# Kernel optimization log

Hardware: AMD Instinct MI355X
Metric: run time of the kernel (lower is better)

The kernel has to match this reference:

```python
import math
import jax, jax.numpy as jnp
from jax import lax

D_MODEL = 1024
BATCH = 4
SEQ = 8192
DEPTH = 4

GRID_W = 64
CTX_LEN = 256
HEAD_DIM = 64
MIX_WIDTH = D_MODEL
N_GROUPS = 4
GROUP_WIDTH = MIX_WIDTH // N_GROUPS
DIFF_HEADS = GROUP_WIDTH // HEAD_DIM
DIFF_QK_DIM = HEAD_DIM // 2
SWA_HEADS = GROUP_WIDTH // HEAD_DIM
SWA_KV_HEADS = 2
SWA_GROUP = SWA_HEADS // SWA_KV_HEADS
SWA_WINDOW = 128
SWA_BLOCK = 128
NA_HEADS = GROUP_WIDTH // HEAD_DIM
NA_ROWS_MAX = 8
NA_COLS = 16
SCONV_CH = GROUP_WIDTH
SCONV_WIDTH = 3
D_FF = 2816
FFN_CONV_WIDTH = 3
Q_BLOCK = 128
ROPE_THETA = 10000.0
EPS = 1e-6
NEG_INF = -1e30

A_Q = DIFF_HEADS * 2 * DIFF_QK_DIM
A_K = A_Q
A_V = DIFF_HEADS * HEAD_DIM
A_COLS = A_Q + A_K + A_V
B_Q = SWA_HEADS * HEAD_DIM
B_KV = SWA_KV_HEADS * HEAD_DIM
B_COLS = B_Q + 2 * B_KV
C_W = NA_HEADS * HEAD_DIM
C_COLS = 3 * C_W
D_COLS = 3 * SCONV_CH
IN_COLS = A_COLS + B_COLS + C_COLS + D_COLS


def rmsnorm(x, w):
    xf = x.astype(jnp.float32)
    y = xf * lax.rsqrt(jnp.mean(xf * xf, axis=-1, keepdims=True) + EPS)
    return (y * w.astype(jnp.float32)).astype(x.dtype)


def modulate(x, shift, scale):
    return x * (1.0 + scale) + shift


def dwconv3(x, w):
    xp = jnp.pad(x, ((0, 0), (1, 1), (0, 0)))
    return xp[:, :-2] * w[0] + xp[:, 1:-1] * w[1] + xp[:, 2:] * w[2]


def axial_rope_angles(n_tokens, dim):
    t = jnp.arange(n_tokens)
    rows = (t // GRID_W).astype(jnp.float32)
    cols = (t % GRID_W).astype(jnp.float32)
    quarter = dim // 4
    freqs = ROPE_THETA ** (-(jnp.arange(quarter, dtype=jnp.float32) / quarter))
    return rows[:, None] * freqs[None], cols[:, None] * freqs[None]


def _rot_half(x, ang):
    cos = jnp.cos(ang).astype(x.dtype)
    sin = jnp.sin(ang).astype(x.dtype)
    x1, x2 = jnp.split(x, 2, axis=-1)
    return jnp.concatenate([x1 * cos - x2 * sin, x2 * cos + x1 * sin], axis=-1)


def apply_axial_rope(x, ang_row, ang_col):
    half = x.shape[-1] // 2
    return jnp.concatenate([_rot_half(x[..., :half], ang_row), _rot_half(x[..., half:], ang_col)], axis=-1)


def merge_heads(o):
    b, h, s, d = o.shape
    return o.transpose(0, 2, 1, 3).reshape(b, s, h * d)


def diff_attention(h_l, h_c, lam_q1, lam_k1, lam_q2, lam_k2, subln_w, layer_idx, ang_row, ang_col, need_ctx):
    f32 = jnp.float32
    lambda_init = 0.8 - 0.6 * math.exp(-0.3 * layer_idx)
    lam = (jnp.exp(jnp.sum(lam_q1.astype(f32) * lam_k1.astype(f32)))
           - jnp.exp(jnp.sum(lam_q2.astype(f32) * lam_k2.astype(f32))) + lambda_init)
    scale = DIFF_QK_DIM ** -0.5

    def qkv(h):
        b, s, _ = h.shape
        q = h[..., :A_Q].reshape(b, s, DIFF_HEADS, 2, DIFF_QK_DIM).transpose(0, 2, 3, 1, 4)
        k = h[..., A_Q:A_Q + A_K].reshape(b, s, DIFF_HEADS, 2, DIFF_QK_DIM).transpose(0, 2, 3, 1, 4)
        v = h[..., A_Q + A_K:].reshape(b, s, DIFF_HEADS, HEAD_DIM).transpose(0, 2, 1, 3)
        return q, k, v

    def attend(q, k, v):
        s = jnp.einsum('bhiqd,bhikd->bhiqk', q, k).astype(f32) * scale
        p = jax.nn.softmax(s, axis=-1)
        w = (p[:, :, 0] - lam * p[:, :, 1]).astype(v.dtype)
        o = jnp.einsum('bhqk,bhkd->bhqd', w, v)
        return rmsnorm(o, subln_w) * (1.0 - lambda_init)

    ql, kl, vl = qkv(h_l)
    qc, kc, vc = qkv(h_c)
    ql = apply_axial_rope(ql, ang_row, ang_col)
    kl = apply_axial_rope(kl, ang_row, ang_col)
    k_all = jnp.concatenate([kl, kc], axis=3)
    v_all = jnp.concatenate([vl, vc], axis=2)
    b, h, _, s, d = ql.shape
    nb = s // Q_BLOCK
    qb = ql.reshape(b, h, 2, nb, Q_BLOCK, d).transpose(3, 0, 1, 2, 4, 5)
    ob = lax.map(lambda q: attend(q, k_all, v_all), qb)
    o_l = merge_heads(ob.transpose(1, 2, 0, 3, 4).reshape(b, h, s, HEAD_DIM))
    o_c = merge_heads(attend(qc, kc, vc)) if need_ctx else None
    return o_l, o_c


def window_gqa(h_l, h_c, sink, ang_row, ang_col, need_ctx):
    f32 = jnp.float32
    scale = HEAD_DIM ** -0.5
    sink_f = sink.astype(f32).reshape(SWA_KV_HEADS, SWA_GROUP)

    def qkv(h):
        b, s, _ = h.shape
        q = h[..., :B_Q].reshape(b, s, SWA_KV_HEADS, SWA_GROUP, HEAD_DIM).transpose(0, 2, 3, 1, 4)
        k = h[..., B_Q:B_Q + B_KV].reshape(b, s, SWA_KV_HEADS, HEAD_DIM).transpose(0, 2, 1, 3)
        v = h[..., B_Q + B_KV:].reshape(b, s, SWA_KV_HEADS, HEAD_DIM).transpose(0, 2, 1, 3)
        return q, k, v

    ql, kl, vl = qkv(h_l)
    qc, kc, vc = qkv(h_c)
    ql = apply_axial_rope(ql, ang_row, ang_col)
    kl = apply_axial_rope(kl, ang_row, ang_col)
    b, _, _, s, d = ql.shape
    n_ctx = kc.shape[2]
    nb = s // SWA_BLOCK
    pad = ((0, 0), (0, 0), (SWA_BLOCK, SWA_BLOCK), (0, 0))
    kp = jnp.pad(kl, pad).reshape(b, SWA_KV_HEADS, nb + 2, SWA_BLOCK, d)
    vp = jnp.pad(vl, pad).reshape(b, SWA_KV_HEADS, nb + 2, SWA_BLOCK, d)
    kband = jnp.concatenate([kp[:, :, 0:nb], kp[:, :, 1:nb + 1], kp[:, :, 2:nb + 2]], axis=3)
    vband = jnp.concatenate([vp[:, :, 0:nb], vp[:, :, 1:nb + 1], vp[:, :, 2:nb + 2]], axis=3)
    qb = ql.reshape(b, SWA_KV_HEADS, SWA_GROUP, nb, SWA_BLOCK, d)
    s_loc = jnp.einsum('bkgnqd,bknjd->bkgnqj', qb, kband).astype(f32) * scale
    blk = jnp.arange(nb)[:, None, None]
    qpos = blk * SWA_BLOCK + jnp.arange(SWA_BLOCK)[None, :, None]
    kpos = blk * SWA_BLOCK - SWA_BLOCK + jnp.arange(3 * SWA_BLOCK)[None, None, :]
    band = (jnp.abs(kpos - qpos) <= SWA_WINDOW) & (kpos >= 0) & (kpos < s)
    s_loc = jnp.where(band, s_loc, NEG_INF)
    s_ctx = jnp.einsum('bkgnqd,bkld->bkgnql', qb, kc).astype(f32) * scale
    s_snk = jnp.broadcast_to(sink_f[None, :, :, None, None, None], s_loc.shape[:-1] + (1,))
    p = jax.nn.softmax(jnp.concatenate([s_loc, s_ctx, s_snk], axis=-1), axis=-1)
    nk = 3 * SWA_BLOCK
    o = (jnp.einsum('bkgnqj,bknjd->bkgnqd', p[..., :nk].astype(vl.dtype), vband)
         + jnp.einsum('bkgnql,bkld->bkgnqd', p[..., nk:nk + n_ctx].astype(vl.dtype), vc))
    o_l = merge_heads(o.reshape(b, SWA_HEADS, s, d))
    o_c = None
    if need_ctx:
        sc = jnp.einsum('bkgqd,bkld->bkgql', qc, kc).astype(f32) * scale
        sc_snk = jnp.broadcast_to(sink_f[None, :, :, None, None], sc.shape[:-1] + (1,))
        pc = jax.nn.softmax(jnp.concatenate([sc, sc_snk], axis=-1), axis=-1)
        oc = jnp.einsum('bkgql,bkld->bkgqd', pc[..., :n_ctx].astype(vc.dtype), vc)
        o_c = merge_heads(oc.reshape(b, SWA_HEADS, n_ctx, d))
    return o_l, o_c


def neighborhood_attention(h_l, h_c, rpb, need_ctx):
    f32 = jnp.float32
    scale = HEAD_DIM ** -0.5

    def qkv(h):
        b, s, _ = h.shape
        q = h[..., :C_W].reshape(b, s, NA_HEADS, HEAD_DIM).transpose(0, 2, 1, 3)
        k = h[..., C_W:2 * C_W].reshape(b, s, NA_HEADS, HEAD_DIM).transpose(0, 2, 1, 3)
        v = h[..., 2 * C_W:].reshape(b, s, NA_HEADS, HEAD_DIM).transpose(0, 2, 1, 3)
        return q, k, v

    ql, kl, vl = qkv(h_l)
    qc, kc, vc = qkv(h_c)
    b, h, s, d = ql.shape
    n_ctx = kc.shape[2]
    rows = s // GRID_W
    kr = min(NA_ROWS_MAX, rows)
    qg = ql.reshape(b, h, rows, GRID_W, d)
    kg = kl.reshape(b, h, rows, GRID_W, d)
    vg = vl.reshape(b, h, rows, GRID_W, d)
    r = jnp.arange(rows)
    row_start = jnp.clip(r - kr // 2, 0, rows - kr)
    key_rows = row_start[:, None] + jnp.arange(kr)[None, :]
    krows = jnp.take(kg, key_rows, axis=2)
    vrows = jnp.take(vg, key_rows, axis=2)
    s_loc = jnp.einsum('bhrqd,bhrjcd->bhrqjc', qg, krows).astype(f32) * scale
    cq = jnp.arange(GRID_W)
    col_start = jnp.clip(cq - NA_COLS // 2, 0, GRID_W - NA_COLS)
    ck = jnp.arange(GRID_W)
    col_mask = (ck[None, :] >= col_start[:, None]) & (ck[None, :] < col_start[:, None] + NA_COLS)
    dr = key_rows - r[:, None]
    dc = jnp.clip(ck[None, :] - cq[:, None], -(NA_COLS - 1), NA_COLS - 1)
    bias = rpb[:, (dr + NA_ROWS_MAX - 1)[:, None, :, None], (dc + NA_COLS - 1)[None, :, None, :]]
    s_loc = jnp.where(col_mask[None, None, None, :, None, :], s_loc + bias[None].astype(f32), NEG_INF)
    s_loc = s_loc.reshape(b, h, rows, GRID_W, kr * GRID_W)
    s_ctx = jnp.einsum('bhrqd,bhld->bhrql', qg, kc).astype(f32) * scale
    p = jax.nn.softmax(jnp.concatenate([s_loc, s_ctx], axis=-1), axis=-1)
    nk = kr * GRID_W
    p_loc = p[..., :nk].reshape(b, h, rows, GRID_W, kr, GRID_W).astype(vl.dtype)
    o = (jnp.einsum('bhrqjc,bhrjcd->bhrqd', p_loc, vrows)
         + jnp.einsum('bhrql,bhld->bhrqd', p[..., nk:].astype(vl.dtype), vc))
    o_l = merge_heads(o.reshape(b, h, s, d))
    o_c = None
    if need_ctx:
        sc = jnp.einsum('bhqd,bhkd->bhqk', qc, kc).astype(f32) * scale
        pc = jax.nn.softmax(sc, axis=-1).astype(vc.dtype)
        o_c = merge_heads(jnp.einsum('bhqk,bhkd->bhqd', pc, vc))
    return o_l, o_c


def short_conv_mixer(h_l, h_c, conv_w, need_ctx):
    def run(h):
        bg = h[..., :SCONV_CH]
        cg = h[..., SCONV_CH:2 * SCONV_CH]
        xi = h[..., 2 * SCONV_CH:]
        return bg * dwconv3(cg * xi, conv_w)
    o_l = run(h_l)
    o_c = run(h_c) if need_ctx else None
    return o_l, o_c


def conv_ffn(h, w_up, conv_w, conv_b, w_down):
    u = dwconv3(h @ w_up, conv_w) + conv_b
    g, v = jnp.split(u, 2, axis=-1)
    return (jax.nn.silu(g) * v) @ w_down


def setup_inputs(seed: int = 0) -> dict:
    key = jax.random.key(seed)
# ... rest of the reference not shown
```

## Files before the change

### kernel.hip

```cpp
#include <hip/hip_runtime.h>
#include <hip/hip_cooperative_groups.h>
#include <cstdio>
#include <cstdint>
namespace cg = cooperative_groups;

#ifndef MK_MULTI
#define MK_MULTI 0
#endif

#ifndef REP_IN
#define REP_IN 1
#endif
#ifndef REP_UP
#define REP_UP 1
#endif
#ifndef REP_A
#define REP_A 1
#endif
#ifndef REP_OD
#define REP_OD 1
#endif
#ifndef REP_P
#define REP_P 1
#endif
// ... 263 lines not shown
            PG8_BAR; PG8_WAIT_L(0); PG8_MMA(1, 0, At, B0); PG8_BAR; PG8_SCHED;
            PG8_STAGE(PG8_SB(1, 1), b3 + hstep, voffB);
            PG8_WAIT_V(6); PG8_BAR; PG8_MMA(1, 1, At, B1); PG8_BAR;
            }
        }
        if constexpr (ALIGN_EPI) { if (wr == 0) PG8_BAR; }
        if constexpr (!Epi::AFTER_DRAIN) { E(acc, cur, wr, wc, fr, fq); S.done(cur); }
        if (!has_next) break;
#pragma unroll
        for (int a = 0; a < 2; ++a)
#pragma unroll
            for (int b = 0; b < 2; ++b)
#pragma unroll
                for (int m = 0; m < 4; ++m)
#pragma unroll
                    for (int n = 0; n < 2; ++n) acc[a][b][m][n] = (f32x4){0.f, 0.f, 0.f, 0.f};
        cur = nxt; cA = nA; cB = nB; ++ui;
        if constexpr (ALIGN_EPI) { if (wr == 1) PG8_BAR; }
    }
    PG8_WAIT_V(0);
    if constexpr (!ALIGN_EPI) { if (wr == 0) PG8_BAR; }
    PG8_BAR;
    if constexpr (Epi::AFTER_DRAIN) { E.fused(acc, cur, wr, wc, fr, fq, lds, wid, lane); S.done(cur); }
#undef PG8_SA
#undef PG8_SB
#undef PG8_STAGE
#undef PG8_LDA
#undef PG8_LDB
#undef PG8_MMA
#undef PG8_WAIT_V
#undef PG8_WAIT_L
#undef PG8_BAR
#undef PG8_SCHED
}
}
#define LAS __attribute__((address_space(3)))
typedef unsigned short bf16_t;
typedef short bf16x8 __attribute__((ext_vector_type(8)));
typedef short s16x4 __attribute__((ext_vector_type(4)));
typedef float f32x4 __attribute__((ext_vector_type(4)));
typedef float f32x16 __attribute__((ext_vector_type(16)));
typedef unsigned u32x4 __attribute__((ext_vector_type(4)));
typedef unsigned u32x2 __attribute__((ext_vector_type(2)));

constexpr int DM = 1024, NB = 4, SEQ = 8192, DEPTH = 4, CTXL = 256;
constexpr int ML = NB * SEQ, MC = NB * CTXL, MT = ML + MC;
constexpr int INC = 2816, DFF = 2816, UPC = 5632;
constexpr int NMX_L = NB * 33, NMX_ALL = NB * 33 + NB * 2;
constexpr float LOG2E = 1.4426950408889634f;

constexpr size_t MiB = 1u << 20;
constexpr size_t WS_MOD = 1 * MiB;
constexpr size_t WS_MODP = 2 * MiB;
constexpr size_t WS_TAB = 10 * MiB;
constexpr size_t WS_XC = 11 * MiB;
constexpr size_t WS_W = 16 * MiB;
constexpr size_t W_LAYER = 24 * MiB, W_OUT_OFF = (size_t)2816 * 1024 * 2, W_UP_OFF = W_OUT_OFF + (size_t)1024 * 1024 * 2, W_DN_OFF = W_UP_OFF + (size_t)5632 * 1024 * 2;
constexpr size_t WS_XN = 112 * MiB;
constexpr size_t WS_O = 182 * MiB;
constexpr size_t WS_H = 248 * MiB;
constexpr size_t WS_END = WS_H + (size_t)MT * 2816 * 2;
static_assert(W_DN_OFF + (size_t)1024 * 2816 * 2 <= W_LAYER, "weights per layer");
static_assert(WS_XN + (size_t)NMX_ALL * 256 * 1024 * 2 <= WS_O && WS_O + (size_t)MT * 1024 * 2 <= WS_H && WS_END <= 512 * MiB, "ws map");

constexpr int RING_BYTES = 135168;
constexpr int LDS_BYTES = 147456;

__device__ __forceinline__ unsigned pkbf(float lo, float hi) { unsigned r; asm volatile("v_cvt_pk_bf16_f32 %0, %1, %2" : "=v"(r) : "v"(lo), "v"(hi)); return r; }
__device__ __forceinline__ float bflo(unsigned w) { return __uint_as_float(w << 16); }
__device__ __forceinline__ float bfhi(unsigned w) { return __uint_as_float(w & 0xffff0000u); }
__device__ __forceinline__ float wave_sum(float v, int lane) {
#pragma unroll
    for (int o = 1; o < 64; o <<= 1) v += __int_as_float(__builtin_amdgcn_ds_bpermute((lane ^ o) << 2, __float_as_int(v)));
    return v;
}
__device__ __forceinline__ float xhalf_max(float v) { auto rr = __builtin_amdgcn_permlane32_swap(__float_as_uint(v), __float_as_uint(v), false, false); return fmaxf(__uint_as_float(rr[0]), __uint_as_float(rr[1])); }
__device__ __forceinline__ float xhalf_sum(float v) { auto rr = __builtin_amdgcn_permlane32_swap(__float_as_uint(v), __float_as_uint(v), false, false); return __uint_as_float(rr[0]) + __uint_as_float(rr[1]); }

namespace att {
constexpr int KP = 144, VP = 136;
constexpr int L_KS = 0, L_VT = 64 * KP, L_RPB = L_VT + 64 * VP, L_END = L_RPB + 2048;
__device__ __forceinline__ int crow(int r, int h) { return (r & 3) + 8 * (r >> 2) + 4 * h; }

struct TileRegs { u32x4 k, v; };
__device__ __forceinline__ void tile_gload(TileRegs& R, const bf16_t* H, int krow, int kcol, int vcol, int tid) {
    const int key = tid >> 3, ch = tid & 7;
    const bf16_t* p = H + (size_t)(krow + key) * INC;
    R.k = *(const u32x4*)(p + kcol + 8 * ch); R.v = *(const u32x4*)(p + vcol + 8 * ch);
}
__device__ __forceinline__ void tile_swrite(const TileRegs& R, LAS unsigned char* lds, int tid) {
    const int key = tid >> 3, ch = tid & 7;
    *(LAS u32x4*)(lds + L_KS + key * KP + ch * 16) = R.k;
    LAS unsigned short* vt = (LAS unsigned short*)(lds + L_VT);
#pragma unroll
    for (int j = 0; j < 4; ++j) { const unsigned w = R.v[j]; vt[(8 * ch + 2 * j) * (VP / 2) + key] = (unsigned short)(w & 0xffffu); vt[(8 * ch + 2 * j + 1) * (VP / 2) + key] = (unsigned short)(w >> 16); }
}
template <int KS0, int NKS>
__device__ __forceinline__ f32x16 qk_block(const LAS unsigned char* lds, int kb, int r32, int hh, const bf16x8 (&qf)[4]) {
    f32x16 s = {0.f, 0.f, 0.f, 0.f, 0.f, 0.f, 0.f, 0.f, 0.f, 0.f, 0.f, 0.f, 0.f, 0.f, 0.f, 0.f};
#pragma unroll
    for (int ks = KS0; ks < KS0 + NKS; ++ks) {
        const bf16x8 kf = *(const LAS bf16x8*)(lds + L_KS + (kb * 32 + r32) * KP + ks * 32 + hh * 16);
        s = __builtin_amdgcn_mfma_f32_32x32x16_bf16(kf, qf[ks], s, 0, 0, 0);
    }
    return s;
}
__device__ __forceinline__ void softmax_pv(f32x16 (&s)[2], float& m, float& l, f32x16 (&O)[2], const LAS unsigned char* lds, int r32, int hh) {
    float mx = s[0][0];
#pragma unroll
    for (int r = 1; r < 16; ++r) mx = fmaxf(mx, s[0][r]);
#pragma unroll
    for (int r = 0; r < 16; ++r) mx = fmaxf(mx, s[1][r]);
    mx = xhalf_max(mx);
    __builtin_amdgcn_sched_barrier(0);
    const float mn = fmaxf(m, mx);
    const float alpha = __builtin_amdgcn_exp2f(m - mn);
    m = mn; l *= alpha;
#pragma unroll
    for (int r = 0; r < 16; ++r) { O[0][r] *= alpha; O[1][r] *= alpha; }
    float ps = 0.f;
#pragma unroll
    for (int kb = 0; kb < 2; ++kb)
#pragma unroll
        for (int r = 0; r < 16; ++r) { const float p = __builtin_amdgcn_exp2f(s[kb][r] - mn); s[kb][r] = p; ps += p; }
    l += ps;
    __builtin_amdgcn_sched_barrier(0);
#pragma unroll
    for (int kb = 0; kb < 2; ++kb)
#pragma unroll
        for (int sk = 0; sk < 2; ++sk) {
            __builtin_amdgcn_sched_barrier(0);
            u32x4 pw; pw.x = pkbf(s[kb][8 * sk + 0], s[kb][8 * sk + 1]); pw.y = pkbf(s[kb][8 * sk + 2], s[kb][8 * sk + 3]);
            pw.z = pkbf(s[kb][8 * sk + 4], s[kb][8 * sk + 5]); pw.w = pkbf(s[kb][8 * sk + 6], s[kb][8 * sk + 7]);
            const bf16x8 pf = __builtin_bit_cast(bf16x8, pw);
#pragma unroll
            for (int dvb = 0; dvb < 2; ++dvb) {
                const LAS unsigned char* a = lds + L_VT + (dvb * 32 + r32) * VP + (kb * 32 + 16 * sk + 4 * hh) * 2;
                const s16x4 lo = *(const LAS s16x4*)a, hi = *(const LAS s16x4*)(a + 16);
                const bf16x8 vf = {lo[0], lo[1], lo[2], lo[3], hi[0], hi[1], hi[2], hi[3]};
                O[dvb] = __builtin_amdgcn_mfma_f32_32x32x16_bf16(vf, pf, O[dvb], 0, 0, 0);
            }
        }
}
__device__ __forceinline__ void store_o(const f32x16 (&o)[2], bf16_t* orow, int hh) {
#pragma unroll
    for (int dvb = 0; dvb < 2; ++dvb)
#pragma unroll
        for (int g = 0; g < 4; ++g) {
            u32x2 w; w.x = pkbf(o[dvb][4 * g], o[dvb][4 * g + 1]); w.y = pkbf(o[dvb][4 * g + 2], o[dvb][4 * g + 3]);
            *(u32x2*)(orow + dvb * 32 + 8 * g + 4 * hh) = w;
        }
}

template <bool CTXQ>
__device__ __forceinline__ void unit_A(LAS unsigned char* lds, const bf16_t* H, bf16_t* Ob, int b, int h, int qb, float lam, float ofac, const float* subw) {
    const int tid = pg8_ltid(), lane = tid & 63, r32 = lane & 31, hh = lane >> 5, wid = tid >> 6;
    const int qrow = CTXQ ? (ML + b * CTXL + wid * 32 + r32) : (b * SEQ + qb * 256 + wid * 32 + r32);
    const int qcol = h * 64, kcol = 256 + h * 64, vcol = 512 + h * 64;
    bf16x8 qf[4];
#pragma unroll
    for (int ks = 0; ks < 4; ++ks) qf[ks] = *(const bf16x8*)(H + (size_t)qrow * INC + qcol + 16 * ks + 8 * hh);
    const int NT = CTXQ ? 4 : 132;
    f32x16 O1[2], O2[2];
#pragma unroll
    for (int r = 0; r < 16; ++r) { O1[0][r] = 0.f; O1[1][r] = 0.f; O2[0][r] = 0.f; O2[1][r] = 0.f; }
    float m1 = -INFINITY, m2 = -INFINITY, l1 = 0.f, l2 = 0.f;
    TileRegs R;
    tile_gload(R, H, CTXQ ? (ML + b * CTXL) : (b * SEQ), kcol, vcol, tid);
    for (int t = 0; t < NT; ++t) {
        __syncthreads();
        tile_swrite(R, lds, tid);
        __syncthreads();
        if (t + 1 < NT) { const int tn = t + 1; const int krow = CTXQ ? (ML + b * CTXL + 64 * tn) : (tn < 128 ? b * SEQ + 64 * tn : ML + b * CTXL + 64 * (tn - 128)); tile_gload(R, H, krow, kcol, vcol, tid); }
        { f32x16 s[2]; s[0] = qk_block<0, 2>(lds, 0, r32, hh, qf); s[1] = qk_block<0, 2>(lds, 1, r32, hh, qf); softmax_pv(s, m1, l1, O1, lds, r32, hh); }
        __builtin_amdgcn_sched_barrier(0);
        { f32x16 s[2]; s[0] = qk_block<2, 2>(lds, 0, r32, hh, qf); s[1] = qk_block<2, 2>(lds, 1, r32, hh, qf); softmax_pv(s, m2, l2, O2, lds, r32, hh); }
        __builtin_amdgcn_sched_barrier(0);
    }
    l1 = xhalf_sum(l1); l2 = xhalf_sum(l2);
    const float i1 = 1.f / l1, i2 = lam / l2;
    float ss = 0.f;
#pragma unroll
    for (int dvb = 0; dvb < 2; ++dvb)
#pragma unroll
        for (int r = 0; r < 16; ++r) { const float o = O1[dvb][r] * i1 - O2[dvb][r] * i2; O1[dvb][r] = o; ss += o * o; }
    ss = xhalf_sum(ss);
    const float rn = rsqrtf(ss * (1.f / 64.f) + 1e-6f) * ofac;
#pragma unroll
    for (int dvb = 0; dvb < 2; ++dvb)
#pragma unroll
        for (int g = 0; g < 4; ++g) {
            const f32x4 w = *(const f32x4*)(subw + dvb * 32 + 8 * g + 4 * hh);
#pragma unroll
            for (int e = 0; e < 4; ++e) O1[dvb][4 * g + e] *= rn * w[e];
        }
    store_o(O1, Ob + (size_t)qrow * DM + h * 64, hh);
}

template <int MODE> __device__ __forceinline__ int tile_row_f(int t, int b, int lo, int nloc) {
    if (MODE == 1) return (t < nloc) ? (b * SEQ + 64 * (lo + t)) : (ML + b * CTXL + 64 * (t - nloc));
    if (MODE == 2) return (t < 4) ? (ML + b * CTXL + 64 * t) : (b * SEQ + 64 * (lo + t - 4));
    return ML + b * CTXL + 64 * t;
}
template <int MODE>
__device__ __forceinline__ void unit_BC(LAS unsigned char* lds, const bf16_t* H, bf16_t* Ob, int b, int hd, int blk, const float* sink_l, const float* rpb_l) {
    const int tid = pg8_ltid(), lane = tid & 63, r32 = lane & 31, hh = lane >> 5, wid = tid >> 6;
    int qrow, qcol, kcol, vcol, ocol, qpos = 0, r_w = 0, qc = 0, lo = 0, nloc = 0;
    float m = -INFINITY, l = 0.f;
    if (MODE == 1) {
        const int g = wid >> 2, head = hd * 2 + g; qpos = 128 * blk + 32 * (wid & 3) + r32; qrow = b * SEQ + qpos;
        qcol = 768 + head * 64; kcol = 1024 + hd * 64; vcol = 1152 + hd * 64; ocol = 256 + head * 64;
        lo = 2 * blk - 2; if (lo < 0) lo = 0; int hi = 2 * blk + 3; if (hi > 127) hi = 127; nloc = hi - lo + 1;
        m = sink_l[head] * LOG2E; l = (hh == 0) ? 1.f : 0.f;
    } else if (MODE == 3) {
        const int head = hd * 2 + blk; qrow = ML + b * CTXL + wid * 32 + r32;
        qcol = 768 + head * 64; kcol = 1024 + hd * 64; vcol = 1152 + hd * 64; ocol = 256 + head * 64;
        m = sink_l[head] * LOG2E; l = (hh == 0) ? 1.f : 0.f;
    } else if (MODE == 2) {
        r_w = 4 * blk + (wid >> 1); qc = 32 * (wid & 1) + r32; qrow = b * SEQ + r_w * 64 + qc;
        qcol = 1280 + hd * 64; kcol = 1536 + hd * 64; vcol = 1792 + hd * 64; ocol = 512 + hd * 64;
        int a0 = 4 * blk - 4; if (a0 < 0) a0 = 0; if (a0 > 120) a0 = 120; int a3 = 4 * blk + 3 - 4; if (a3 < 0) a3 = 0; if (a3 > 120) a3 = 120;
        lo = a0; nloc = a3 + 7 - a0 + 1;
    } else {
        qrow = ML + b * CTXL + wid * 32 + r32;
        qcol = 1280 + hd * 64; kcol = 1536 + hd * 64; vcol = 1792 + hd * 64; ocol = 512 + hd * 64;
    }
    bf16x8 qf[4];
#pragma unroll
    for (int ks = 0; ks < 4; ++ks) qf[ks] = *(const bf16x8*)(H + (size_t)qrow * INC + qcol + 16 * ks + 8 * hh);
    f32x16 O[2];
#pragma unroll
    for (int r = 0; r < 16; ++r) { O[0][r] = 0.f; O[1][r] = 0.f; }
    const int NT = 4 + nloc;
    int rs = 0;
    if (MODE == 2) { rs = r_w - 4; if (rs < 0) rs = 0; if (rs > 120) rs = 120; }
    const LAS float* rpbs = (const LAS float*)(lds + L_RPB);
    TileRegs R;
    tile_gload(R, H, tile_row_f<MODE>(0, b, lo, nloc), kcol, vcol, tid);
    for (int t = 0; t < NT; ++t) {
        __syncthreads();
        tile_swrite(R, lds, tid);
        if (MODE == 2 && t == 0) { for (int i = tid; i < 465; i += 512) ((LAS float*)(lds + L_RPB))[i] = rpb_l[hd * 465 + i] * LOG2E; }
        __syncthreads();
        if (t + 1 < NT) tile_gload(R, H, tile_row_f<MODE>(t + 1, b, lo, nloc), kcol, vcol, tid);
        bool active = true; int kr = 0;
        if (MODE == 2 && t >= 4) { kr = lo + t - 4; active = (kr >= rs) && (kr < rs + 8); }
        if (active) {
            f32x16 s[2]; s[0] = qk_block<0, 4>(lds, 0, r32, hh, qf); s[1] = qk_block<0, 4>(lds, 1, r32, hh, qf);
            if (MODE == 1 && t < nloc) {
                const int kbase = 64 * (lo + t) - qpos;
#pragma unroll
                for (int kb = 0; kb < 2; ++kb)
#pragma unroll
                    for (int r = 0; r < 16; ++r) { const int d = kbase + kb * 32 + crow(r, hh); if (d > 128 || d < -128) s[kb][r] = -INFINITY; }
            }
            if (MODE == 2 && t >= 4) {
                int cs = qc - 8; if (cs < 0) cs = 0; if (cs > 48) cs = 48;
                const int bbase = (kr - r_w + 7) * 31 + 15 - qc;
#pragma unroll
                for (int kb = 0; kb < 2; ++kb)
#pragma unroll
                    for (int r = 0; r < 16; ++r) {
                        const int kc = kb * 32 + crow(r, hh);
                        const bool ok = (kc >= cs) && (kc < cs + 16);
                        int bi = bbase + kc; bi = ok ? bi : 0;
                        const float bias = rpbs[bi];
                        s[kb][r] = ok ? (s[kb][r] + bias) : -INFINITY;
                    }
            }
            softmax_pv(s, m, l, O, lds, r32, hh);
        }
    }
    l = xhalf_sum(l);
    const float il = 1.f / l;
#pragma unroll
    for (int r = 0; r < 16; ++r) { O[0][r] *= il; O[1][r] *= il; }
    store_o(O, Ob + (size_t)qrow * DM + ocol, hh);
}
}
__device__ __forceinline__ float silu_f(float v) { return v / (1.f + __expf(-v)); }

__device__ __forceinline__ int wrow_map(int type, int n) {
    if (type == 1) { if (n < 512) { const int p = n & 31, blk = p >> 3; const int np = (blk == 1) ? p + 8 : ((blk == 2) ? p - 8 : p); return (n & ~31) + np; } return n; }
    if (type == 2) { const int half = (n >= 2816) ? 1 : 0; const int j = n - half * 2816; return (j >> 7) * 256 + half * 128 + (j & 127); }
    return n;
}
__device__ __forceinline__ void transpose_item(const float* W, int K, int N, bf16_t* WT, int type, LAS float* scr, int item, int lane) {
    const int nblk = N / 32, kb = item / nblk, nb = item - kb * nblk, k0 = 64 * kb, n0 = 32 * nb;
#pragma unroll 8
    for (int i = 0; i < 32; ++i) { const int kk = 2 * i + (lane >> 5); scr[kk * 33 + (lane & 31)] = W[(size_t)(k0 + kk) * N + n0 + (lane & 31)]; }
    asm volatile("s_waitcnt lgkmcnt(0)" ::: "memory");
    const int c = lane & 7;
#pragma unroll
    for (int j = 0; j < 4; ++j) {
        const int n = (lane >> 3) + 8 * j; const LAS float* s = scr + (8 * c) * 33 + n;
        u32x4 o; o.x = pkbf(s[0 * 33], s[1 * 33]); o.y = pkbf(s[2 * 33], s[3 * 33]); o.z = pkbf(s[4 * 33], s[5 * 33]); o.w = pkbf(s[6 * 33], s[7 * 33]);
        *(u32x4*)(WT + (size_t)wrow_map(type, n0 + n) * K + k0 + 8 * c) = o;
    }
    asm volatile("s_waitcnt lgkmcnt(0)" ::: "memory");
}

__device__ __forceinline__ void sincos_f(float x, float& c, float& s) {
    const float k = rintf(x * 0.636619772f);
    float r = fmaf(-k, 1.57079625129699707031f, x); r = fmaf(-k, 7.54978941586159635335e-08f, r);
    const float r2 = r * r;
    const float sr = r * (1.f + r2 * (-1.f / 6 + r2 * (1.f / 120 + r2 * (-1.f / 5040 + r2 * (1.f / 362880)))));
    const float cr = 1.f + r2 * (-0.5f + r2 * (1.f / 24 + r2 * (-1.f / 720 + r2 * (1.f / 40320 + r2 * (-1.f / 3628800)))));
    const int q = ((int)k) & 3;
    s = (q == 0) ? sr : (q == 1) ? cr : (q == 2) ? -sr : -cr;
    c = (q == 0) ? cr : (q == 1) ? -sr : (q == 2) ? -cr : sr;
}

__device__ __forceinline__ void norm_mod_row(const float* src, const float* nw, const float* sh, const float* sc, bf16_t* dst, int lane) {
    u32x2* o8 = (u32x2*)dst + lane;
    if (src == nullptr) {
#pragma unroll
        for (int j = 0; j < 4; ++j) o8[64 * j] = (u32x2){0u, 0u};
        return;
    }
    const f32x4* xr = (const f32x4*)src + lane;
    f32x4 v[4]; float s = 0.f;
#pragma unroll
    for (int j = 0; j < 4; ++j) { v[j] = xr[64 * j]; s += (v[j][0] * v[j][0] + v[j][1] * v[j][1]) + (v[j][2] * v[j][2] + v[j][3] * v[j][3]); }
    const float rstd = rsqrtf(wave_sum(s, lane) * (1.f / 1024.f) + 1e-6f);
#pragma unroll
    for (int j = 0; j < 4; ++j) {
        const int k = 4 * (64 * j + lane);
        const f32x4 w = *(const f32x4*)(nw + k), a = *(const f32x4*)(sc + k), d = *(const f32x4*)(sh + k);
        f32x4 y;
#pragma unroll
        for (int e = 0; e < 4; ++e) y[e] = (v[j][e] * rstd * w[e]) * (1.f + a[e]) + d[e];
        u32x2 p; p.x = pkbf(y[0], y[1]); p.y = pkbf(y[2], y[3]);
// ... 76 lines not shown

__global__ void __launch_bounds__(512, 2) fwd_kernel(Args a) {
    extern __shared__ __attribute__((aligned(16))) unsigned char lds_raw[];
    LAS unsigned char* lds = (LAS unsigned char*)lds_raw;
    volatile LAS unsigned* bar_st = (volatile LAS unsigned*)(lds + RING_BYTES + 64);
    if (threadIdx.x < 2) bar_st[threadIdx.x] = 0u;
    __syncthreads();
    if (kargs()->coop) (void)xcd_barrier_post((unsigned*)kargs()->ws, bar_st);
    const int ph_lo = kargs()->ph_lo, ph_hi = kargs()->ph_hi;
    for (int ph = ph_lo; ph < ph_hi; ++ph) {
        KArgs ka = kargs();
        const int tid = pg8_ltid(), lane = tid & 63, wave = __builtin_amdgcn_readfirstlane(tid >> 6);
        int G = gridDim.x, bx = blockIdx.x; asm volatile("" : "+s"(G), "+s"(bx));
        const int vcu = (G % 8 == 0) ? (bx % 8) * (G / 8) + bx / 8 : bx;
        const int gw = vcu * 8 + wave, NGW = G * 8;
        unsigned char* ws = ka->ws;
        float* MOD = (float*)(ws + WS_MOD); float* MODP = (float*)(ws + WS_MODP);
        float* tabA = (float*)(ws + WS_TAB); float* tabB = tabA + 128 * 8 * 2;
        float* XC = (float*)(ws + WS_XC);
        bf16_t* XN = (bf16_t*)(ws + WS_XN); bf16_t* Ob = (bf16_t*)(ws + WS_O); bf16_t* Hb = (bf16_t*)(ws + WS_H); bf16_t* ACT = Hb;
        float* XL = ka->out;
        if (ph == 0) {
          for (int rep = 0; rep < REP_P; ++rep) {
            const float* w_mod = ka->in[6]; const float* c_in = ka->in[1]; const float* cctx_in = ka->in[3];
            for (int it = gw; it < 1536; it += NGW) {
                const int ks = it & 15, cgp = (it >> 4) % 24, l = it / 384;
                const int n0 = cgp * 256 + lane * 4;
                f32x4 acc[5];
#pragma unroll
                for (int s = 0; s < 5; ++s) acc[s] = (f32x4){0.f, 0.f, 0.f, 0.f};
                const float* wp = w_mod + ((size_t)l * 1024 + ks * 64) * 6144 + n0;
                for (int kk = 0; kk < 64; ++kk) {
                    const int k = ks * 64 + kk;
                    const f32x4 w = *(const f32x4*)(wp + (size_t)kk * 6144);
#pragma unroll
                    for (int s = 0; s < 4; ++s) acc[s] += silu_f(c_in[s * 1024 + k]) * w;
                    acc[4] += silu_f(cctx_in[k]) * w;
                }
#pragma unroll
                for (int s = 0; s < 5; ++s) *(f32x4*)(MODP + ((size_t)(ks * 4 + l) * 5 + s) * 6144 + n0) = acc[s];
            }
            LAS float* scr = (LAS float*)(lds + wave * 16384);
            for (int it = gw; it < 4 * 6144; it += NGW) {
                const int l = it / 6144; int r = it - l * 6144;
                unsigned char* wl = ws + WS_W + (size_t)l * W_LAYER;
                if (r < 1408) { transpose_item(ka->in[8] + (size_t)l * 1024 * 2816, 1024, 2816, (bf16_t*)wl, 1, scr, r, lane); continue; } r -= 1408;
                if (r < 512) { transpose_item(ka->in[9] + (size_t)l * 1024 * 1024, 1024, 1024, (bf16_t*)(wl + W_OUT_OFF), 0, scr, r, lane); continue; } r -= 512;
                if (r < 2816) { transpose_item(ka->in[18] + (size_t)l * 1024 * 5632, 1024, 5632, (bf16_t*)(wl + W_UP_OFF), 2, scr, r, lane); continue; } r -= 2816;
                transpose_item(ka->in[21] + (size_t)l * 2816 * 1024, 2816, 1024, (bf16_t*)(wl + W_DN_OFF), 0, scr, r, lane);
            }
            for (int idx = vcu * 512 + tid; idx < 3072; idx += G * 512) {
                int pos, i; float e;
                if (idx < 1024) { pos = idx >> 3; i = idx & 7; e = (float)i * 0.125f; } else { const int j = idx - 1024; pos = j >> 4; i = j & 15; e = (float)i * 0.0625f; }
                const float freq = exp2f(-e * 13.287712379549449f);
                const float ang = (float)pos * freq;
                float cc, ss; sincos_f(ang, cc, ss);
                float* tp = (idx < 1024) ? (tabA + idx * 2) : (tabB + (idx - 1024) * 2);
                tp[0] = cc; tp[1] = ss;
            }
          }
        } else if (ph == 1) {
            const float* b_mod = ka->in[7];
            for (int idx = vcu * 512 + tid; idx < 4 * 5 * 6144; idx += G * 512) {
                const int l = idx / 30720, n = idx % 6144;
                float s = b_mod[l * 6144 + n];
#pragma unroll
                for (int ks = 0; ks < 16; ++ks) s += MODP[(size_t)ks * 122880 + idx];
                MOD[idx] = s;
            }
        } else if (ph == N_PHASES - 1) {
            const float* fw = ka->in[22];
            for (int m = gw; m < ML; m += NGW) {
                f32x4* xr = (f32x4*)(XL + (size_t)m * DM) + lane;
                f32x4 v[4]; float s = 0.f;
#pragma unroll
                for (int j = 0; j < 4; ++j) { v[j] = xr[64 * j]; s += (v[j][0] * v[j][0] + v[j][1] * v[j][1]) + (v[j][2] * v[j][2] + v[j][3] * v[j][3]); }
                const float rstd = rsqrtf(wave_sum(s, lane) * (1.f / 1024.f) + 1e-6f);
#pragma unroll
                for (int j = 0; j < 4; ++j) { const f32x4 w = *(const f32x4*)(fw + 4 * (64 * j + lane)); xr[64 * j] = v[j] * rstd * w; }
            }
        } else {
            const int l = (ph - 2) / 7, k = (ph - 2) % 7;
            const bool need_ctx = l < DEPTH - 1;
            const float* modl = MOD + (size_t)l * 5 * 6144;
            unsigned char* wl = ws + WS_W + (size_t)l * W_LAYER;
            const float* srcL = (l == 0) ? ka->in[0] : XL;
            const float* srcC = (l == 0) ? ka->in[2] : XC;
            if (k == 0) {
                const float* nw = ka->in[4] + l * 1024;
                for (int rep = 0; rep < REP_M; ++rep) for (int m = gw; m < MT; m += NGW) {
                    const bool lat = m < ML; const int slot = lat ? (m >> 13) : 4;
                    const float* src = lat ? (srcL + (size_t)m * DM) : (srcC + (size_t)(m - ML) * DM);
                    norm_mod_row(src, nw, modl + slot * 6144, modl + slot * 6144 + 1024, XN + (size_t)m * DM, lane);
                }
            } else if (k == 1) {
                pg8::Gemm g{XN, (const bf16_t*)wl, MT, INC, DM}; pg8::StaticOrder S; S.init(MT, INC, G, bx);
                pg8::EpiInProj E{Hb, tabA, tabB};
#ifndef DIS_IN
                for (int rep = 0; rep < REP_IN; ++rep) pg8::gemm_phase<pg8::EpiInProj, pg8::StaticOrder, true, true>(lds, g, S, E);
#endif
            } else if (k == 2) {
                float lam, ofac;
                {
                    float d1 = 0.f, d2 = 0.f;
                    for (int i = 0; i < 32; ++i) { d1 += ka->in[10][l * 32 + i] * ka->in[11][l * 32 + i]; d2 += ka->in[12][l * 32 + i] * ka->in[13][l * 32 + i]; }
                    const float li = 0.8f - 0.6f * expf(-0.3f * (float)l);
                    lam = expf(d1) - expf(d2) + li; ofac = 1.f - li;
                }
                const float* subw = ka->in[14] + l * 64; const float* sink_l = ka->in[15] + l * 4; const float* rpb_l = ka->in[16] + (size_t)l * 4 * 465;
#ifndef DIS_A
                for (int rep = 0; rep < REP_A; ++rep) for (int u = vcu; u < 512; u += G) att::unit_A<false>(lds, Hb, Ob, u >> 7, (u >> 5) & 3, u & 31, lam, ofac, subw);
#endif
#ifndef DIS_B
                for (int rep = 0; rep < REP_M; ++rep) for (int u = vcu; u < 512; u += G) att::unit_BC<1>(lds, Hb, Ob, u >> 7, (u >> 6) & 1, u & 63, sink_l, rpb_l);
#endif
#ifndef DIS_C
                for (int rep = 0; rep < REP_M; ++rep) for (int u = vcu; u < 512; u += G) att::unit_BC<2>(lds, Hb, Ob, u >> 7, (u >> 5) & 3, u & 31, sink_l, rpb_l);
#endif
#ifndef DIS_CTX
                if (need_ctx) {
                    for (int rep = 0; rep < REP_M; ++rep) for (int u = vcu; u < 48; u += G) {
                        const int kind = u >> 4, bh = u & 15;
                        if (kind == 0) att::unit_A<true>(lds, Hb, Ob, bh >> 2, bh & 3, 0, lam, ofac, subw);
                        else if (kind == 1) att::unit_BC<3>(lds, Hb, Ob, bh >> 2, (bh >> 1) & 1, bh & 1, sink_l, rpb_l);
                        else att::unit_BC<4>(lds, Hb, Ob, bh >> 2, bh & 3, 0, sink_l, rpb_l);
                    }
                }
#endif
                {
                    const float* cwl = ka->in[17] + (size_t)l * 3 * 256;
                    const int rows = need_ctx ? MT : ML;
                    for (int rep = 0; rep < REP_M; ++rep) for (int idx = vcu * 512 + tid; idx < rows * 32; idx += G * 512) {
                        const int row = idx >> 5, c0 = (idx & 31) * 8;
                        int t, len; if (row < ML) { t = row & 8191; len = SEQ; } else { t = (row - ML) & 255; len = CTXL; }
                        const bf16_t* hp = Hb + (size_t)row * INC + 2048 + c0;
                        const u32x4 bg = *(const u32x4*)hp, cg1 = *(const u32x4*)(hp + 256), xi1 = *(const u32x4*)(hp + 512);
                        u32x4 cg0 = {0u, 0u, 0u, 0u}, xi0 = cg0, cg2 = cg0, xi2 = cg0;
                        if (t > 0) { cg0 = *(const u32x4*)(hp - INC + 256); xi0 = *(const u32x4*)(hp - INC + 512); }
                        if (t < len - 1) { cg2 = *(const u32x4*)(hp + INC + 256); xi2 = *(const u32x4*)(hp + INC + 512); }
                        float w0[8], w1[8], w2[8];
#pragma unroll
                        for (int e = 0; e < 8; ++e) { w0[e] = cwl[c0 + e]; w1[e] = cwl[256 + c0 + e]; w2[e] = cwl[512 + c0 + e]; }
                        u32x4 ow;
#pragma unroll
                        for (int e = 0; e < 4; ++e) {
                            const float ylo = w0[2 * e] * bflo(cg0[e]) * bflo(xi0[e]) + w1[2 * e] * bflo(cg1[e]) * bflo(xi1[e]) + w2[2 * e] * bflo(cg2[e]) * bflo(xi2[e]);
                            const float yhi = w0[2 * e + 1] * bfhi(cg0[e]) * bfhi(xi0[e]) + w1[2 * e + 1] * bfhi(cg1[e]) * bfhi(xi1[e]) + w2[2 * e + 1] * bfhi(cg2[e]) * bfhi(xi2[e]);
                            ow[e] = pkbf(bflo(bg[e]) * ylo, bfhi(bg[e]) * yhi);
                        }
                        *(u32x4*)(Ob + (size_t)row * DM + 768 + c0) = ow;
                    }
                }
                __syncthreads();
            } else if (k == 3) {
                const int M = need_ctx ? MT : ML;
                pg8::Gemm g{Ob, (const bf16_t*)(wl + W_OUT_OFF), M, DM, DM}; pg8::StaticOrder S; S.init(M, DM, G, bx);
                pg8::EpiRes E{srcL, srcC, XL, XC, modl, 2048};
#ifndef DIS_OUT
#if REP_OD > 1
                { pg8::EpiRes E2{srcL, srcC, (float*)Hb, (float*)Hb + (size_t)ML * DM, modl, 2048}; pg8::gemm_phase<pg8::EpiRes, pg8::StaticOrder, true, true>(lds, g, S, E2); }
#endif
                pg8::gemm_phase<pg8::EpiRes, pg8::StaticOrder, true, true>(lds, g, S, E);
#endif
            } else if (k == 4) {
                const float* nw = ka->in[5] + l * 1024;
                const int nrows = (need_ctx ? NMX_ALL : NMX_L) * 256;
                for (int rep = 0; rep < REP_M; ++rep) for (int e = gw; e < nrows; e += NGW) {
                    const int pm = e >> 8, j = e & 255;
                    int t, slot; const float* base; int len;
                    if (pm < NMX_L) { const int s = pm / 33, ti = pm - s * 33; t = 254 * ti - 1 + j; len = SEQ; slot = s; base = XL + (size_t)s * SEQ * DM; }
                    else { const int q = pm - NMX_L; const int s = q >> 1, ti = q & 1; t = 254 * ti - 1 + j; len = CTXL; slot = 4; base = XC + (size_t)s * CTXL * DM; }
                    const float* src = (t >= 0 && t < len) ? (base + (size_t)t * DM) : nullptr;
                    norm_mod_row(src, nw, modl + slot * 6144 + 3072, modl + slot * 6144 + 4096, XN + (size_t)e * DM, lane);
                }
            } else if (k == 5) {
                const int nM = need_ctx ? NMX_ALL : NMX_L;
                pg8::Gemm g{XN, (const bf16_t*)(wl + W_UP_OFF), nM * 256, UPC, DM}; pg8::StaticOrder S; S.init(nM * 256, UPC, G, bx);
                pg8::EpiUpConv E{ACT, ka->in[19] + (size_t)l * 3 * UPC, ka->in[20] + (size_t)l * UPC};
                pg8::OneUnit one;
#ifndef DIS_UP
                for (int rep = 0; rep < REP_UP; ++rep) for (int i = 0; S.next(i, one.u); ++i) pg8::gemm_phase<pg8::EpiUpConv, pg8::OneUnit, false, true>(lds, g, one, E);
#endif
            } else {
                const int M = need_ctx ? MT : ML;
                pg8::Gemm g{ACT, (const bf16_t*)(wl + W_DN_OFF), M, DM, DFF}; pg8::StaticOrder S; S.init(M, DM, G, bx);
                pg8::EpiRes E{XL, XC, XL, XC, modl, 5120};
#ifndef DIS_DN
#if REP_OD > 1
                { pg8::EpiRes E2{XL, XC, (float*)XN, (float*)XN + (size_t)ML * DM, modl, 5120}; pg8::gemm_phase<pg8::EpiRes, pg8::StaticOrder, true, true>(lds, g, S, E2); }
#endif
                pg8::gemm_phase<pg8::EpiRes, pg8::StaticOrder, true, true>(lds, g, S, E);
#endif
            }
        }
        if (ph + 1 < ph_hi && kargs()->coop) {
            if (ph == 0) cg::this_grid().sync();
            else { XcdBarrier b; b.bar = (unsigned*)kargs()->ws; b.x = xb_xcc_id(); b.st = bar_st; xcd_barrier(b); }
        }
    }
}

extern "C" void kernel_launch(void* const* d_in, const int* in_sizes, int n_in, void* d_out, int out_size, void* d_ws, size_t ws_size, hipStream_t stream) {
    static int grid = 0;
    if (grid == 0) {
        if (n_in != 23 || out_size != ML * DM || ws_size < WS_END) { fprintf(stderr, "kernel_launch: unexpected shapes (n_in %d out %d ws %zu need %zu)\n", n_in, out_size, ws_size, (size_t)WS_END); grid = -1; return; }
        int dev = 0, cus = 0, per_cu = 0;
        if (hipGetDevice(&dev) != hipSuccess || hipDeviceGetAttribute(&cus, hipDeviceAttributeMultiprocessorCount, dev) != hipSuccess) { grid = -1; return; }
        if (hipFuncSetAttribute((const void*)fwd_kernel, hipFuncAttributeMaxDynamicSharedMemorySize, LDS_BYTES) != hipSuccess) { fprintf(stderr, "kernel_launch: hipFuncSetAttribute failed\n"); grid = -1; return; }
        if (hipOccupancyMaxActiveBlocksPerMultiprocessor(&per_cu, (const void*)fwd_kernel, 512, LDS_BYTES) != hipSuccess || per_cu < 1) fprintf(stderr, "kernel_launch: occupancy query says %d\n", per_cu);
        (void)hipGetLastError();
        grid = cus;
    }
    if (grid < 0) return;
    Args a{};
    for (int i = 0; i < 23; ++i) a.in[i] = (const float*)d_in[i];
    a.out = (float*)d_out; a.ws = (unsigned char*)d_ws;
#if MK_MULTI
    for (int ph = 0; ph < N_PHASES; ++ph) {
        a.ph_lo = ph; a.ph_hi = ph + 1; a.coop = 0;
        hipLaunchKernelGGL(fwd_kernel, dim3(grid), dim3(512), LDS_BYTES, stream, a);
    }
#else
    a.ph_lo = 0; a.ph_hi = N_PHASES; a.coop = 1;
    if (hipMemsetAsync(d_ws, 0, 16384, stream) != hipSuccess) { fprintf(stderr, "kernel_launch: memset failed\n"); return; }
    void* args[] = {&a};
    hipError_t e = hipLaunchCooperativeKernel((const void*)fwd_kernel, dim3(grid), dim3(512), args, LDS_BYTES, stream);
    if (e != hipSuccess) fprintf(stderr, "cooperative launch failed: %s (grid %d)\n", hipGetErrorString(e), grid);
#endif
}
```

Measured before the change: 8.306 ms.

## Double-buffer diff-attention K/V tiles and skip online-softmax rescaling via threshold

Result: faster. 7.624 ms (-8.2%).

```diff
diff --git a/kernel.hip b/kernel.hip
--- a/kernel.hip
+++ b/kernel.hip
@@ -439,32 +439,110 @@
         }
 }
 
+constexpr int A_KP = 144, A_VP = 192, A_VOFF = 64 * A_KP, A_BUF = A_VOFF + 64 * A_VP;
+constexpr float ATHR = 10.f;
+typedef short v4i16_t __attribute__((ext_vector_type(4)));
+__device__ __forceinline__ s16x4 vtr(const LAS unsigned char* p) { return __builtin_bit_cast(s16x4, __builtin_amdgcn_ds_read_tr16_b64_v4i16((LAS v4i16_t*)p)); }
+__device__ __forceinline__ void tileA_swrite(const TileRegs& R, LAS unsigned char* buf, int tid) {
+    const int key = tid >> 3, ch = tid & 7;
+    *(LAS u32x4*)(buf + key * A_KP + ch * 16) = R.k;
+    *(LAS u32x4*)(buf + A_VOFF + key * A_VP + ch * 16) = R.v;
+}
+__device__ __forceinline__ float max16(const f32x16& s) {
+    float a = fmaxf(fmaxf(s[0], s[1]), s[2]), b = fmaxf(fmaxf(s[3], s[4]), s[5]), c = fmaxf(fmaxf(s[6], s[7]), s[8]), d = fmaxf(fmaxf(s[9], s[10]), s[11]);
+    a = fmaxf(fmaxf(a, s[12]), s[13]); b = fmaxf(fmaxf(b, s[14]), s[15]);
+    return fmaxf(fmaxf(a, b), fmaxf(c, d));
+}
+__device__ __forceinline__ float expsum16(f32x16& s) {
+    float a = 0.f, b = 0.f, c = 0.f, d = 0.f;
+#pragma unroll
+    for (int r = 0; r < 16; r += 4) {
+        s[r] = __builtin_amdgcn_exp2f(s[r]); s[r + 1] = __builtin_amdgcn_exp2f(s[r + 1]); s[r + 2] = __builtin_amdgcn_exp2f(s[r + 2]); s[r + 3] = __builtin_amdgcn_exp2f(s[r + 3]);
+        a += s[r]; b += s[r + 1]; c += s[r + 2]; d += s[r + 3];
+    }
+    return (a + b) + (c + d);
+}
+__device__ __forceinline__ bf16x8 packp(const f32x16& s, int sk) {
+    u32x4 pw; pw.x = pkbf(s[8 * sk + 0], s[8 * sk + 1]); pw.y = pkbf(s[8 * sk + 2], s[8 * sk + 3]); pw.z = pkbf(s[8 * sk + 4], s[8 * sk + 5]); pw.w = pkbf(s[8 * sk + 6], s[8 * sk + 7]);
+    return __builtin_bit_cast(bf16x8, pw);
+}
+struct AState { float mref, l; bool have; };
+__device__ __forceinline__ void slowA(f32x16 (&S)[2], float mxc, AState& st, f32x16 (&O)[2], bool first) {
+    const bool trig = first ? (__any((mxc > ATHR) || (mxc < -ATHR)) != 0) : (__any(mxc - st.mref > ATHR) != 0);
+    if (trig) {
+        const float dl = first ? mxc : fmaxf(mxc - st.mref, 0.f);
+        const float alpha = __builtin_amdgcn_exp2f(-dl);
+        st.mref += dl; st.l *= alpha; st.have = true;
+#pragma unroll
+        for (int r = 0; r < 16; ++r) { O[0][r] *= alpha; O[1][r] *= alpha; }
+    }
+    if (st.have) {
+#pragma unroll
+        for (int r = 0; r < 16; ++r) { S[0][r] -= st.mref; S[1][r] -= st.mref; }
+    }
+}
 template <bool CTXQ>
 __device__ __forceinline__ void unit_A(LAS unsigned char* lds, const bf16_t* H, bf16_t* Ob, int b, int h, int qb, float lam, float ofac, const float* subw) {
     const int tid = pg8_ltid(), lane = tid & 63, r32 = lane & 31, hh = lane >> 5, wid = tid >> 6;
     const int qrow = CTXQ ? (ML + b * CTXL + wid * 32 + r32) : (b * SEQ + qb * 256 + wid * 32 + r32);
     const int qcol = h * 64, kcol = 256 + h * 64, vcol = 512 + h * 64;
-    bf16x8 qf[4];
-#pragma unroll
-    for (int ks = 0; ks < 4; ++ks) qf[ks] = *(const bf16x8*)(H + (size_t)qrow * INC + qcol + 16 * ks + 8 * hh);
     const int NT = CTXQ ? 4 : 132;
     f32x16 O1[2], O2[2];
 #pragma unroll
     for (int r = 0; r < 16; ++r) { O1[0][r] = 0.f; O1[1][r] = 0.f; O2[0][r] = 0.f; O2[1][r] = 0.f; }
-    float m1 = -INFINITY, m2 = -INFINITY, l1 = 0.f, l2 = 0.f;
+    AState st1{0.f, 0.f, false}, st2{0.f, 0.f, false};
+    const int voff = A_VOFF + (4 * hh + ((lane & 15) >> 2)) * A_VP + (((lane >> 4) & 1) * 16 + (lane & 3) * 4) * 2;
+    const int krow0 = CTXQ ? (ML + b * CTXL) : (b * SEQ);
+    LAS unsigned char* qs = lds + 2 * A_BUF + (wid * 32 + r32) * A_KP + hh * 16;
     TileRegs R;
-    tile_gload(R, H, CTXQ ? (ML + b * CTXL) : (b * SEQ), kcol, vcol, tid);
+    __syncthreads();
+#pragma unroll
+    for (int ks = 0; ks < 4; ++ks) *(LAS bf16x8*)(qs + ks * 32) = *(const bf16x8*)(H + (size_t)qrow * INC + qcol + 16 * ks + 8 * hh);
+    tile_gload(R, H, krow0, kcol, vcol, tid);
+    tileA_swrite(R, lds, tid);
+    tile_gload(R, H, krow0 + 64, kcol, vcol, tid);
+    __syncthreads();
     for (int t = 0; t < NT; ++t) {
+        LAS unsigned char* cur = lds + (t & 1) * A_BUF;
+        if (t + 1 < NT) tileA_swrite(R, lds + ((t + 1) & 1) * A_BUF, tid);
+        f32x16 S1[2], S2[2];
+        {
+            const bf16x8 q0 = *(const LAS bf16x8*)(qs), q1 = *(const LAS bf16x8*)(qs + 32), q2 = *(const LAS bf16x8*)(qs + 64), q3 = *(const LAS bf16x8*)(qs + 96);
+            const f32x16 z = {0.f, 0.f, 0.f, 0.f, 0.f, 0.f, 0.f, 0.f, 0.f, 0.f, 0.f, 0.f, 0.f, 0.f, 0.f, 0.f};
+#pragma unroll
+            for (int kb = 0; kb < 2; ++kb) {
+                const LAS unsigned char* kp = cur + (kb * 32 + r32) * A_KP + hh * 16;
+                const bf16x8 k0 = *(const LAS bf16x8*)(kp), k1 = *(const LAS bf16x8*)(kp + 32), k2 = *(const LAS bf16x8*)(kp + 64), k3 = *(const LAS bf16x8*)(kp + 96);
+                S1[kb] = __builtin_amdgcn_mfma_f32_32x32x16_bf16(k0, q0, z, 0, 0, 0);
+                S2[kb] = __builtin_amdgcn_mfma_f32_32x32x16_bf16(k2, q2, z, 0, 0, 0);
+                S1[kb] = __builtin_amdgcn_mfma_f32_32x32x16_bf16(k1, q1, S1[kb], 0, 0, 0);
+                S2[kb] = __builtin_amdgcn_mfma_f32_32x32x16_bf16(k3, q3, S2[kb], 0, 0, 0);
+            }
+        }
+        const float mx1 = xhalf_max(fmaxf(max16(S1[0]), max16(S1[1]))), mx2 = xhalf_max(fmaxf(max16(S2[0]), max16(S2[1])));
+        const bool first = (t == 0);
+        const bool quiet = first ? (__any((fabsf(mx1) > ATHR) || (fabsf(mx2) > ATHR)) == 0) : (__any((mx1 - st1.mref > ATHR) || (mx2 - st2.mref > ATHR)) == 0);
+        if (__builtin_expect(!(quiet && !st1.have && !st2.have), 0)) { slowA(S1, mx1, st1, O1, first); slowA(S2, mx2, st2, O2, first); }
+        if (t + 2 < NT) { const int tn = t + 2; const int krow = CTXQ ? (krow0 + 64 * tn) : (tn < 128 ? b * SEQ + 64 * tn : ML + b * CTXL + 64 * (tn - 128)); tile_gload(R, H, krow, kcol, vcol, tid); }
+#pragma unroll
+        for (int kb = 0; kb < 2; ++kb) {
+            st1.l += expsum16(S1[kb]); st2.l += expsum16(S2[kb]);
+#pragma unroll
+            for (int sk = 0; sk < 2; ++sk) {
+                const bf16x8 p1 = packp(S1[kb], sk), p2 = packp(S2[kb], sk);
+#pragma unroll
+                for (int dvb = 0; dvb < 2; ++dvb) {
+                    const LAS unsigned char* a = cur + voff + (kb * 32 + 16 * sk) * A_VP + dvb * 64;
+                    const s16x4 lo = vtr(a), hi = vtr(a + 8 * A_VP);
+                    const bf16x8 vf = {lo[0], lo[1], lo[2], lo[3], hi[0], hi[1], hi[2], hi[3]};
+                    O1[dvb] = __builtin_amdgcn_mfma_f32_32x32x16_bf16(vf, p1, O1[dvb], 0, 0, 0);
+                    O2[dvb] = __builtin_amdgcn_mfma_f32_32x32x16_bf16(vf, p2, O2[dvb], 0, 0, 0);
+                }
+            }
+        }
         __syncthreads();
-        tile_swrite(R, lds, tid);
-        __syncthreads();
-        if (t + 1 < NT) { const int tn = t + 1; const int krow = CTXQ ? (ML + b * CTXL + 64 * tn) : (tn < 128 ? b * SEQ + 64 * tn : ML + b * CTXL + 64 * (tn - 128)); tile_gload(R, H, krow, kcol, vcol, tid); }
-        { f32x16 s[2]; s[0] = qk_block<0, 2>(lds, 0, r32, hh, qf); s[1] = qk_block<0, 2>(lds, 1, r32, hh, qf); softmax_pv(s, m1, l1, O1, lds, r32, hh); }
-        __builtin_amdgcn_sched_barrier(0);
-        { f32x16 s[2]; s[0] = qk_block<2, 2>(lds, 0, r32, hh, qf); s[1] = qk_block<2, 2>(lds, 1, r32, hh, qf); softmax_pv(s, m2, l2, O2, lds, r32, hh); }
-        __builtin_amdgcn_sched_barrier(0);
-    }
-    l1 = xhalf_sum(l1); l2 = xhalf_sum(l2);
+    }
+    const float l1 = xhalf_sum(st1.l), l2 = xhalf_sum(st2.l);
     const float i1 = 1.f / l1, i2 = lam / l2;
     float ss = 0.f;
 #pragma unroll
@@ -847,16 +925,6 @@
                     }
                 }
                 __syncthreads();
-            } else if (k == 3) {
-                const int M = need_ctx ? MT : ML;
-                pg8::Gemm g{Ob, (const bf16_t*)(wl + W_OUT_OFF), M, DM, DM}; pg8::StaticOrder S; S.init(M, DM, G, bx);
-                pg8::EpiRes E{srcL, srcC, XL, XC, modl, 2048};
-#ifndef DIS_OUT
-#if REP_OD > 1
-                { pg8::EpiRes E2{srcL, srcC, (float*)Hb, (float*)Hb + (size_t)ML * DM, modl, 2048}; pg8::gemm_phase<pg8::EpiRes, pg8::StaticOrder, true, true>(lds, g, S, E2); }
-#endif
-                pg8::gemm_phase<pg8::EpiRes, pg8::StaticOrder, true, true>(lds, g, S, E);
-#endif
             } else if (k == 4) {
                 const float* nw = ka->in[5] + l * 1024;
                 const int nrows = (need_ctx ? NMX_ALL : NMX_L) * 256;
@@ -877,12 +945,12 @@
                 for (int rep = 0; rep < REP_UP; ++rep) for (int i = 0; S.next(i, one.u); ++i) pg8::gemm_phase<pg8::EpiUpConv, pg8::OneUnit, false, true>(lds, g, one, E);
 #endif
             } else {
-                const int M = need_ctx ? MT : ML;
-                pg8::Gemm g{ACT, (const bf16_t*)(wl + W_DN_OFF), M, DM, DFF}; pg8::StaticOrder S; S.init(M, DM, G, bx);
-                pg8::EpiRes E{XL, XC, XL, XC, modl, 5120};
-#ifndef DIS_DN
+                const int M = need_ctx ? MT : ML; const bool isout = (k == 3);
+                pg8::Gemm g{isout ? (const bf16_t*)Ob : (const bf16_t*)ACT, (const bf16_t*)(wl + (isout ? W_OUT_OFF : W_DN_OFF)), M, DM, isout ? DM : DFF}; pg8::StaticOrder S; S.init(M, DM, G, bx);
+                pg8::EpiRes E{isout ? srcL : (const float*)XL, isout ? srcC : (const float*)XC, XL, XC, modl, isout ? 2048 : 5120};
+#ifndef DIS_OUT
 #if REP_OD > 1
-                { pg8::EpiRes E2{XL, XC, (float*)XN, (float*)XN + (size_t)ML * DM, modl, 5120}; pg8::gemm_phase<pg8::EpiRes, pg8::StaticOrder, true, true>(lds, g, S, E2); }
+                { pg8::EpiRes E2 = E; E2.outL = isout ? (float*)Hb : (float*)XN; E2.outC = E2.outL + (size_t)ML * DM; pg8::gemm_phase<pg8::EpiRes, pg8::StaticOrder, true, true>(lds, g, S, E2); }
 #endif
                 pg8::gemm_phase<pg8::EpiRes, pg8::StaticOrder, true, true>(lds, g, S, E);
 #endif
```
